# Kernel optimization log

Hardware: AMD Instinct MI355X
Metric: run time of the kernel (lower is better)

## Reference

```python
import math, functools
import jax, jax.numpy as jnp
from jax import lax
import numpy as np

D_MODEL = 1024
BATCH = 8
SEQ = 2048
DEPTH = 2

GRID_W = 64
CTX_LEN = 256
N_EVEN = (DEPTH + 1) // 2
N_ODD = DEPTH // 2
D_FF = 2816
FFN_RES = 0.5
N_MOD = 9
EPS = 1e-6
ROPE_THETA = 10000.0
Q_BLOCK = 128
CHUNK = 64

MLA_HEADS = 8
MLA_NOPE = 64
MLA_ROPE = 32
MLA_QK = MLA_NOPE + MLA_ROPE
MLA_V = 64
MLA_Q_RANK = 384
MLA_KV_RANK = 256
MLA_VW = MLA_HEADS * MLA_V

GDN_HEADS = 8
GDN_DK = 64
GDN_DV = 64
GDN_CONV = 5
GDN_QK = GDN_HEADS * GDN_DK
GDN_VW = GDN_HEADS * GDN_DV

GLA_HEADS = 4
GLA_DK = 64
GLA_DV = 128
GLA_RANK = 16
GLA_TAU = 16.0
GLA_QK = GLA_HEADS * GLA_DK
GLA_VW = GLA_HEADS * GLA_DV

SWA_HEADS = 8
SWA_KV_HEADS = 2
SWA_DH = 64
SWA_WINDOW = 128
SWA_QW = SWA_HEADS * SWA_DH
SWA_KW = SWA_KV_HEADS * SWA_DH

EVEN_SPLITS = (MLA_Q_RANK, MLA_KV_RANK, MLA_ROPE, GDN_QK, GDN_QK, GDN_VW,
               GDN_HEADS, GDN_HEADS, GDN_HEADS, GDN_HEADS, GDN_VW)
ODD_SPLITS = (GLA_QK, GLA_QK, GLA_VW, GLA_RANK, GLA_RANK, GLA_VW, SWA_QW, SWA_KW, SWA_KW)
EVEN_IN = sum(EVEN_SPLITS)
ODD_IN = sum(ODD_SPLITS)
MIX_EVEN = MLA_VW + GDN_VW
MIX_ODD = GLA_VW + SWA_QW

F32 = jnp.float32


def rms_norm(x, g):
    x32 = x.astype(F32)
    y = x32 * lax.rsqrt(jnp.mean(x32 * x32, axis=-1, keepdims=True) + EPS)
    return (y * g.astype(F32)).astype(x.dtype)


def l2_norm(x):
    x32 = x.astype(F32)
    return (x32 * lax.rsqrt(jnp.sum(x32 * x32, axis=-1, keepdims=True) + EPS)).astype(x.dtype)


def modulate(h, shift, scale):
    return h * (1 + scale) + shift


def split_cols(z, sizes):
    return jnp.split(z, [int(s) for s in np.cumsum(sizes)[:-1]], axis=-1)


def swiglu(h, w_gate, w_up, w_down):
    return (jax.nn.silu(h @ w_gate) * (h @ w_up)) @ w_down


def ffn_half_step(x, g, shift, scale, gate, w_gate, w_up, w_down):
    h = modulate(rms_norm(x, g), shift, scale)
    return x + FFN_RES * gate * swiglu(h, w_gate, w_up, w_down)


def axial_rope_tables(rows, rot_dim):
    t = jnp.arange(rows * GRID_W)
    row = (t // GRID_W).astype(F32)
    col = (t % GRID_W).astype(F32)
    n_freq = rot_dim // 4
    inv = ROPE_THETA ** (-jnp.arange(n_freq, dtype=F32) / n_freq)
    ang = jnp.concatenate([row[:, None] * inv, col[:, None] * inv], axis=-1)
    return jnp.cos(ang), jnp.sin(ang)


def apply_rope(x, cos, sin):
    x1, x2 = jnp.split(x.astype(F32), 2, axis=-1)
    c, s = cos[None, :, None, :], sin[None, :, None, :]
    return jnp.concatenate([x1 * c - x2 * s, x1 * s + x2 * c], axis=-1).astype(x.dtype)


def centred_depthwise_conv(x, w):
    k_w, ch = w.shape
    return lax.conv_general_dilated(x, w[:, None, :].astype(x.dtype), window_strides=(1,),
                                    padding=[(k_w // 2, k_w // 2)],
                                    dimension_numbers=('NWC', 'WIO', 'NWC'),
                                    feature_group_count=ch)


def dense_attention(q, k, v, scale):
    b, n, h, dq = q.shape
    nb = n // Q_BLOCK
    qb = jnp.moveaxis(q.reshape(b, nb, Q_BLOCK, h, dq), 1, 0)

    def block(qi):
        s = jnp.einsum('bqhd,bkhd->bhqk', qi, k, preferred_element_type=F32) * scale
        p = jax.nn.softmax(s, axis=-1).astype(v.dtype)
        return jnp.einsum('bhqk,bkhd->bqhd', p, v, preferred_element_type=F32).astype(q.dtype)

    o = lax.map(block, qb)
    return jnp.moveaxis(o, 0, 1).reshape(b, n, h, v.shape[-1])


def sink_attention(q, k, v, sink, scale):
    b, n, h, dh = q.shape
    g = k.shape[2]
    r = h // g
    qg = q.reshape(b, n, g, r, dh)
    s = jnp.einsum('bqgrd,bkgd->bgrqk', qg, k, preferred_element_type=F32) * scale
    s_sink = jnp.broadcast_to(sink.astype(F32).reshape(1, g, r, 1, 1), s.shape[:-1] + (1,))
    p = jax.nn.softmax(jnp.concatenate([s, s_sink], axis=-1), axis=-1)[..., :-1].astype(v.dtype)
    o = jnp.einsum('bgrqk,bkgd->bqgrd', p, v, preferred_element_type=F32)
    return o.reshape(b, n, h, dh).astype(q.dtype)


def banded_window_attention(q, k, v, k_ctx, v_ctx, sink, scale):
    b, n, h, dh = q.shape
    g = k.shape[2]
    r = h // g
    w = SWA_WINDOW
    nb = n // w
    qb = q.reshape(b, nb, w, g, r, dh)

    def band(t):
        tp = jnp.pad(t, ((0, 0), (w, w), (0, 0), (0, 0))).reshape(b, nb + 2, w, g, dh)
        return jnp.concatenate([tp[:, :-2], tp[:, 1:-1], tp[:, 2:]], axis=2)

    kb, vb = band(k), band(v)
    s_band = jnp.einsum('bnqgrd,bnkgd->bngrqk', qb, kb, preferred_element_type=F32) * scale
    s_ctx = jnp.einsum('bnqgrd,bcgd->bngrqc', qb, k_ctx, preferred_element_type=F32) * scale
    qi = jnp.arange(w)[:, None]
    kr = jnp.arange(3 * w)[None, :]
    kpos = jnp.arange(nb)[:, None, None] * w - w + kr
    rel = kr - qi
    valid = (rel >= 0) & (rel <= 2 * w) & (kpos >= 0) & (kpos < n)
    s_band = jnp.where(valid[None, :, None, None], s_band, -jnp.inf)
    s_sink = jnp.broadcast_to(sink.astype(F32).reshape(1, 1, g, r, 1, 1), s_band.shape[:-1] + (1,))
    p = jax.nn.softmax(jnp.concatenate([s_band, s_ctx, s_sink], axis=-1), axis=-1).astype(v.dtype)
    n_band = 3 * w
    o = (jnp.einsum('bngrqk,bnkgd->bnqgrd', p[..., :n_band], vb, preferred_element_type=F32)
         + jnp.einsum('bngrqc,bcgd->bnqgrd', p[..., n_band:n_band + k_ctx.shape[1]], v_ctx,
                      preferred_element_type=F32))
    return o.reshape(b, n, h, dh).astype(q.dtype)


def to_chunks(t):
    b, n, h = t.shape[:3]
    t = t.reshape(b, n // CHUNK, CHUNK, h, *t.shape[3:])
    return jnp.moveaxis(t, (1, 3), (0, 2))


def from_chunks(t):
    t = jnp.moveaxis(t, (0, 2), (1, 3))
    return t.reshape(t.shape[0], t.shape[1] * t.shape[2], t.shape[3], t.shape[4])


def gated_delta_chunked(q, k, v, g, beta, s0):
    dt = v.dtype
    q, k, v, g, beta = (to_chunks(t.astype(F32)) for t in (q, k, v, g, beta))
    gc = jnp.cumsum(g, axis=-1)
    idx = jnp.arange(CHUNK)
    incl = idx[:, None] >= idx[None, :]
    strict = idx[:, None] > idx[None, :]
    decay = jnp.exp(jnp.where(incl, gc[..., :, None] - gc[..., None, :], -jnp.inf))
    a = jnp.where(strict, beta[..., :, None] * jnp.einsum('nbhid,nbhjd->nbhij', k, k) * decay, 0.0)
    t_mat = a + jnp.eye(CHUNK, dtype=F32)
    solve = functools.partial(lax.linalg.triangular_solve, left_side=True, lower=True, unit_diagonal=True)
    u = solve(t_mat, v * beta[..., None])
    w = solve(t_mat, k * (beta * jnp.exp(gc))[..., None])
    qk = jnp.einsum('nbhid,nbhjd->nbhij', q, k) * decay
    q_dec = q * jnp.exp(gc)[..., None]
    k_dec = k * jnp.exp(gc[..., -1:] - gc)[..., None]
    g_last = jnp.exp(gc[..., -1])

    def step(s, xs):
        u_i, w_i, qk_i, qd_i, kd_i, gl_i = xs
        v_new = u_i - jnp.einsum('bhcd,bhde->bhce', w_i, s)
        o = jnp.einsum('bhcd,bhde->bhce', qd_i, s) + jnp.einsum('bhij,bhje->bhie', qk_i, v_new)
        s = s * gl_i[..., None, None] + jnp.einsum('bhcd,bhce->bhde', kd_i, v_new)
        return s, o

    s_fin, o = lax.scan(step, s0, (u, w, qk, q_dec, k_dec, g_last))
    return from_chunks(o).astype(dt), s_fin


def gla_chunked(q, k, v, log_a, s0):
    dt = v.dtype
    q, k, v, log_a = (to_chunks(t.astype(F32)) for t in (q, k, v, log_a))
    bc = jnp.cumsum(log_a, axis=-2)
    idx = jnp.arange(CHUNK)
    incl = idx[:, None] >= idx[None, :]
    q_dec = q * jnp.exp(bc)
    attn = jnp.where(incl, jnp.einsum('nbhid,nbhjd->nbhij', q_dec, k * jnp.exp(-bc)), 0.0)
    o_intra = jnp.einsum('nbhij,nbhje->nbhie', attn, v)
    b_last = bc[..., -1, :]
    k_dec = k * jnp.exp(b_last[..., None, :] - bc)

    def step(s, xs):
        qd_i, kd_i, v_i, bl_i = xs
        o = jnp.einsum('bhcd,bhde->bhce', qd_i, s)
        s = s * jnp.exp(bl_i)[..., :, None] + jnp.einsum('bhcd,bhce->bhde', kd_i, v_i)
        return s, o

    s_fin, o_inter = lax.scan(step, s0, (q_dec, k_dec, v, b_last))
    return from_chunks(o_intra + o_inter).astype(dt), s_fin


def bidir_prefix_scan(scan_fn, ctx_f, lat_f, ctx_b, lat_b, s0, ctx_out):
    flip = lambda t: jnp.flip(t, axis=1)
    oc_f, sc_f = scan_fn(*ctx_f, s0)
    ol_f, _ = scan_fn(*lat_f, sc_f)
    oc_b, sc_b = scan_fn(*[flip(t) for t in ctx_b], s0)
    ol_b, _ = scan_fn(*[flip(t) for t in lat_b], sc_b)
    o_lat = ol_f + flip(ol_b)
    o_ctx = oc_f + flip(oc_b) if ctx_out else None
    return o_lat, o_ctx


def mla_gdn_mixer(xn, hn, w_in, q_a_norm, w_q_up, kv_a_norm, w_kv_up, q_norm, k_norm,
                  conv_w, a_log, dt_bias, out_norm, w_out, rope, ctx_out):
    b = xn.shape[0]
    zx = split_cols(xn @ w_in, EVEN_SPLITS)
    zh = split_cols(hn @ w_in, EVEN_SPLITS)

    def mla_proj(z, rope_tab):
        cq, ckv, kr = z[0], z[1], z[2]
        n = cq.shape[1]
        q = (rms_norm(cq, q_a_norm) @ w_q_up).reshape(b, n, MLA_HEADS, MLA_QK)
        kv = (rms_norm(ckv, kv_a_norm) @ w_kv_up).reshape(b, n, MLA_HEADS, MLA_NOPE + MLA_V)
        k_nope, v = kv[..., :MLA_NOPE], kv[..., MLA_NOPE:]
        k = jnp.concatenate([k_nope, jnp.broadcast_to(kr[:, :, None, :], (b, n, MLA_HEADS, MLA_ROPE))], axis=-1)
        q, k = rms_norm(q, q_norm), rms_norm(k, k_norm)
        if rope_tab is not None:
            q = jnp.concatenate([q[..., :MLA_NOPE], apply_rope(q[..., MLA_NOPE:], *rope_tab)], axis=-1)
            k = jnp.concatenate([k[..., :MLA_NOPE], apply_rope(k[..., MLA_NOPE:], *rope_tab)], axis=-1)
        return q, k, v
# ... rest of the reference not shown
```

## Files before the change

### kernel.hip

```cpp
#include <hip/hip_runtime.h>
#include <hip/hip_cooperative_groups.h>
#include <cstdio>
namespace cg = cooperative_groups;

#define DI __device__ __forceinline__
typedef unsigned short u16;
typedef short bf16x8 __attribute__((ext_vector_type(8)));
typedef float f32x16 __attribute__((ext_vector_type(16)));
typedef unsigned u32x4 __attribute__((ext_vector_type(4)));
typedef float f32x2 __attribute__((ext_vector_type(2)));
typedef float f32x4v __attribute__((ext_vector_type(4)));
#define LAS3 __attribute__((address_space(3)))
#define MFMA(a, b, c) __builtin_amdgcn_mfma_f32_32x32x16_bf16((a), (b), (c), 0, 0, 0)

constexpr int D = 1024, NB = 8, SEQ = 2048, CTXL = 256;
constexpr int LAT = NB * SEQ, NCTX = NB * CTXL, T = LAT + NCTX;
constexpr int DFF = 2816;
constexpr int EVEN_IN = 2752, EVEN_PAD = 2816, ODD_IN = 2336, ODD_PAD = 2432;
constexpr float EPS = 1e-6f;
constexpr float LOG2E = 1.4426950408889634f;
constexpr int NTHR = 256;
constexpr int SMEM_BYTES = 81920;

constexpr size_t OFF_WGU = 0;
// ... 387 lines not shown
        float* rp = (grow < LAT ? g.xres + (size_t)grow * 1024 : g.hres + (size_t)(grow - LAT) * 1024) + n0 + c4;
        f32x4v x4 = *(const f32x4v*)rp;
        x4 += (m4 * a4) * g.coef;
        *(f32x4v*)rp = x4;
      }
      __syncthreads();
    }
  } else {
    u16* es = (u16*)smem;
#pragma unroll
    for (int mi = 0; mi < MI; ++mi)
#pragma unroll
      for (int ni = 0; ni < 2; ++ni)
#pragma unroll
        for (int i = 0; i < 16; ++i) {
          const int lrow = wm * (32 * MI) + mi * 32 + (i & 3) + 8 * (i >> 2) + 4 * hh;
          const int col = n0 + wn * 64 + ni * 32 + r;
          const float v = acc[mi][ni][i];
          es[lrow * 128 + wn * 64 + ni * 32 + r] = f2bf(v);
          if (g.side != nullptr && col >= g.slo && col < g.slo + 32) g.side[(size_t)(m0 + lrow) * 32 + col - g.slo] = v;
        }
    __syncthreads();
#pragma unroll
    for (int j = 0; j < 4 * MI; ++j) {
      const int lrow = (tid >> 4) + 16 * j, ch = tid & 15;
      const int col = n0 + ch * 8;
      if (col < g.nreal) *(u32x4*)(g.o16 + (size_t)(m0 + lrow) * g.ldo + col) = *(const u32x4*)(es + lrow * 128 + ch * 8);
    }
    __syncthreads();
  }
}

template <int EPI, int MI>
DI void gemm_phase(const GemmDesc& g, char* smem, int vb, int nvb) {
  const bool xm = (nvb & 7) == 0 && (g.nM & 7) == 0;
  const int xcd = vb & 7;
  const int mPer = xm ? (g.nM >> 3) : g.nM;
  const int PM = (mPer % 9 == 0) ? 9 : ((mPer & 7) == 0 ? 8 : ((mPer % 6) == 0 ? 6 : mPer));
  const int per = PM * g.nN;
  const int local = mPer * g.nN;
  const int start = xm ? (vb >> 3) : vb, step = xm ? (nvb >> 3) : nvb;
  const int mbase = xm ? xcd * mPer : 0;
  for (int q = start; q < local; q += step) {
    const int mg = q / per;
    const int rem = q - mg * per;
    const int tn = rem / PM;
    const int tm = mbase + mg * PM + (rem - tn * PM);
    gemm_tile<EPI, MI>(g, tm, tn, smem);
  }
}
template <int EPI>
DI void gemm_auto(GemmDesc& g, int M, char* smem, int vb, int nvb) {
  if (M == T) { g.nM = T / 192; gemm_phase<EPI, 3>(g, smem, vb, nvb); }
  else { g.nM = M / 128; gemm_phase<EPI, 2>(g, smem, vb, nvb); }
}

DI GemmDesc gemm_simple(const u16* A, int lda, const u16* Bt, int K, int M, int Npad) {
  GemmDesc g;
  g.A0 = A; g.lda0 = lda; g.kstep0 = 64; g.ksplit = 1 << 20; g.A1 = A; g.lda1 = lda;
  g.Bt = Bt; g.K = K; g.nM = M / 128; g.nN = Npad / 128;
  g.o16 = nullptr; g.ldo = 0; g.nreal = 0; g.side = nullptr; g.slo = 0;
  g.xres = nullptr; g.hres = nullptr; g.mod = nullptr; g.gidx = 0; g.coef = 0.f;
  return g;
}

DI void mla_finalize(const P& p, char* smem, int vb, int nvb) {
  const int tid_ = get_tid();
  const int lane = tid_ & 63, wave = tid_ >> 6;
  const u16* z = (const u16*)(p.ws + OFF_REGB);
  u16* Q = (u16*)(p.ws + OFF_QB);
  u16* Kb = (u16*)(p.ws + OFF_KB);
  u16* KV = (u16*)(p.ws + OFF_REGA);
  float* sq = (float*)smem + wave * 1824;
  float* skv = sq + 768;
  float* skr = skv + 1024;
  const int h = lane >> 3, sub = lane & 7;
  const float QSCALE = 0.10206207261596575f * LOG2E;
  float qn[12], kn[12];
#pragma unroll
  for (int j = 0; j < 12; ++j) { qn[j] = p.ev_q_norm[sub + 8 * j]; kn[j] = p.ev_k_norm[sub + 8 * j]; }
  for (int t = vb * 4 + wave; t < T; t += nvb * 4) {
    float f[8];
    {
      uint4 v = *(const uint4*)(Q + (size_t)t * 768 + lane * 8);
      unpack8(v, f);
#pragma unroll
      for (int j = 0; j < 8; ++j) sq[lane * 8 + j] = f[j];
      if (lane < 32) {
        v = *(const uint4*)(Q + (size_t)t * 768 + (lane + 64) * 8);
        unpack8(v, f);
#pragma unroll
        for (int j = 0; j < 8; ++j) sq[(lane + 64) * 8 + j] = f[j];
      }
    }
    uint4 kv0 = *(const uint4*)(KV + (size_t)t * 1024 + lane * 8);
    uint4 kv1 = *(const uint4*)(KV + (size_t)t * 1024 + (lane + 64) * 8);
    unpack8(kv0, f);
#pragma unroll
    for (int j = 0; j < 8; ++j) skv[lane * 8 + j] = f[j];
    unpack8(kv1, f);
#pragma unroll
    for (int j = 0; j < 8; ++j) skv[(lane + 64) * 8 + j] = f[j];
    if (lane < 32) skr[lane] = bf2f(z[(size_t)t * EVEN_IN + 640 + lane]);
    float ssq = 0.f, sskv = 0.f;
    if (lane < 48) {
      uint4 v = *(const uint4*)(z + (size_t)t * EVEN_IN + lane * 8);
// ... 220 lines not shown
    _Pragma("unroll") for (int j = 0; j < 2; ++j) {                                                   \
      const int c = tid + 256 * j, key = c >> 3, dc = c & 7;                                          \
      u16* vb = Vt + buf_ * 64 * VSTR + (dc * 8) * VSTR + key;                                        \
      const unsigned w0 = rv[j].x, w1 = rv[j].y, w2 = rv[j].z, w3 = rv[j].w;                          \
      vb[0 * VSTR] = (u16)(w0 & 0xffff); vb[1 * VSTR] = (u16)(w0 >> 16);                              \
      vb[2 * VSTR] = (u16)(w1 & 0xffff); vb[3 * VSTR] = (u16)(w1 >> 16);                              \
      vb[4 * VSTR] = (u16)(w2 & 0xffff); vb[5 * VSTR] = (u16)(w2 >> 16);                              \
      vb[6 * VSTR] = (u16)(w3 & 0xffff); vb[7 * VSTR] = (u16)(w3 >> 16);                              \
    }                                                                                                 \
  }
  f32x16 o[2];
#pragma unroll
  for (int a = 0; a < 2; ++a)
#pragma unroll
    for (int i = 0; i < 16; ++i) o[a][i] = 0.f;
  float m = -INFINITY, lsum = 0.f;
  A_LOADG(0);
  A_STORES(0);
  __syncthreads();
  for (int it = 0; it < nt; ++it) {
    const int buf = it & 1;
    if (it + 1 < nt) A_LOADG(it + 1);
    f32x16 s[2];
#pragma unroll
    for (int mt = 0; mt < 2; ++mt) {
#pragma unroll
      for (int i = 0; i < 16; ++i) s[mt][i] = 0.f;
      const u16* kb = Ks + buf * 64 * KSTR + (mt * 32 + r) * KSTR + hh * 8;
#pragma unroll
      for (int ks = 0; ks < NKS; ++ks) {
        const bf16x8 a = *(const bf16x8*)(kb + ks * 16);
        s[mt] = MFMA(a, bq[ks], s[mt]);
      }
    }
    if (SWA && it >= 4) {
      const int kpos0 = (kt_lo + it - 4) * 64;
      const int qpos = qpos0 + wave * 32 + r;
#pragma unroll
      for (int mt = 0; mt < 2; ++mt)
#pragma unroll
        for (int i = 0; i < 16; ++i) {
          const int kpos = kpos0 + mt * 32 + (i & 3) + 8 * (i >> 2) + 4 * hh;
          const int dlt = kpos - qpos;
          if (dlt > 128 || dlt < -128) s[mt][i] = -INFINITY;
        }
    }
    float mx = -INFINITY;
#pragma unroll
    for (int mt = 0; mt < 2; ++mt)
#pragma unroll
      for (int i = 0; i < 16; ++i) mx = fmaxf(mx, s[mt][i]);
    mx = fmaxf(mx, __shfl_xor(mx, 32));
    const float mnew = fmaxf(m, mx);
    const float alpha = __builtin_amdgcn_exp2f(m - mnew);
    m = mnew;
    float psum = 0.f;
#pragma unroll
    for (int mt = 0; mt < 2; ++mt)
#pragma unroll
      for (int i = 0; i < 16; ++i) {
        const float pv = __builtin_amdgcn_exp2f(s[mt][i] - mnew);
        s[mt][i] = pv;
        psum += pv;
      }
    lsum = lsum * alpha + psum;
#pragma unroll
    for (int a = 0; a < 2; ++a)
#pragma unroll
      for (int i = 0; i < 16; ++i) o[a][i] *= alpha;
#pragma unroll
    for (int mt = 0; mt < 2; ++mt)
#pragma unroll
      for (int sx = 0; sx < 2; ++sx) {
        uint4 pu;
        pu.x = pack2(s[mt][8 * sx + 0], s[mt][8 * sx + 1]);
        pu.y = pack2(s[mt][8 * sx + 2], s[mt][8 * sx + 3]);
        pu.z = pack2(s[mt][8 * sx + 4], s[mt][8 * sx + 5]);
        pu.w = pack2(s[mt][8 * sx + 6], s[mt][8 * sx + 7]);
        const bf16x8 pfv = __builtin_bit_cast(bf16x8, pu);
#pragma unroll
        for (int dt = 0; dt < 2; ++dt) {
          const u16* vp = Vt + buf * 64 * VSTR + (dt * 32 + r) * VSTR + mt * 32 + 16 * sx + 4 * hh;
          const uint2 v0 = *(const uint2*)(vp);
          const uint2 v1 = *(const uint2*)(vp + 8);
          const uint4 vu = make_uint4(v0.x, v0.y, v1.x, v1.y);
          o[dt] = MFMA(__builtin_bit_cast(bf16x8, vu), pfv, o[dt]);
        }
      }
    if (it + 1 < nt) A_STORES(buf ^ 1);
    __syncthreads();
  }
  float l = lsum + __shfl_xor(lsum, 32);
  if (SWA) l += __builtin_amdgcn_exp2f(sink2 - m);
  const float inv = 1.f / l;
  u16* op = O + (size_t)(qrow0 + wave * 32 + r) * ldo + ooff;
#pragma unroll
  for (int dt = 0; dt < 2; ++dt)
#pragma unroll
    for (int g4 = 0; g4 < 4; ++g4) {
      uint2 w;
      w.x = pack2(o[dt][4 * g4 + 0] * inv, o[dt][4 * g4 + 1] * inv);
      w.y = pack2(o[dt][4 * g4 + 2] * inv, o[dt][4 * g4 + 3] * inv);
      *(uint2*)(op + dt * 32 + 8 * g4 + 4 * hh) = w;
    }
}

DI void gdn_chain(const P& p, int cid, char* smem) {
  const int eb = cid & 1, chn = cid >> 1;
  const int dir = chn >> 6, b = (chn >> 3) & 7, h = chn & 7;
  float* qs = (float*)smem;
  float* ks = qs + 4096;
  float* vs = ks + 4096;
  float* ob = vs + 2048;
  float* ps = ob + 2048;
  float* cw = ps + 256;
  u16* Qb = (u16*)(cw + 800);
  u16* Kb16 = Qb + 64 * 72;
  u16* CT = Kb16 + 64 * 72;
  u16* ST0 = CT + 32 * 72;
  float* gcs = (float*)(ST0 + 32 * 72);
  const int tid = get_tid(), lane = tid & 63, wave = tid >> 6;
  const u16* z = (const u16*)(p.ws + OFF_REGB);
  const float* side = (const float*)(p.ws + OFF_SIDE);
  u16* od = (u16*)(p.ws + OFF_ODIR) + (size_t)dir * T * 512;
  __syncthreads();
  for (int i = tid; i < 800; i += NTHR) {
    const int j = i / 160, cc = i % 160;
    const int chi = cc < 64 ? h * 64 + cc : (cc < 128 ? 512 + h * 64 + (cc - 64) : 1024 + h * 64 + eb * 32 + (cc - 128));
    cw[i] = p.ev_conv[j * 1536 + chi];
  }
  const float Aexp = __expf(p.ev_a_log[dir * 8 + h]);
  const float dtb = p.ev_dt_bias[dir * 8 + h];
  __builtin_amdgcn_s_setprio(3);
  f32x2 S[4];
#pragma unroll
  for (int i = 0; i < 4; ++i) S[i] = (f32x2){0.f, 0.f};
  const int dl = lane & 7, ec = wave * 8 + (lane >> 3);
  const int pp = tid >> 2, qd = tid & 3;
  __syncthreads();
  for (int seg = 0; seg < 2; ++seg) {
    const int len = seg == 0 ? CTXL : SEQ;
    const int base = seg == 0 ? LAT + b * CTXL : b * SEQ;
    for (int c = 0; c < len / 64; ++c) {
      {
        const int pos = c * 64 + pp;
        const int tau = dir ? len - 1 - pos : pos;
        float aq[16], ak[16], av[8];
#pragma unroll
        for (int i = 0; i < 16; ++i) { aq[i] = 0.f; ak[i] = 0.f; }
#pragma unroll
        for (int i = 0; i < 8; ++i) av[i] = 0.f;
#pragma unroll
        for (int j = 0; j < 5; ++j) {
          const int tt = tau + j - 2;
          if (tt >= 0 && tt < len) {
            const u16* zr = z + (size_t)(base + tt) * EVEN_IN + h * 64;
            float f[16];
            unpack8(*(const uint4*)(zr + 672 + qd * 16), f); unpack8(*(const uint4*)(zr + 672 + qd * 16 + 8), f + 8);
#pragma unroll
            for (int i = 0; i < 16; ++i) aq[i] += cw[j * 160 + qd * 16 + i] * f[i];
            unpack8(*(const uint4*)(zr + 1184 + qd * 16), f); unpack8(*(const uint4*)(zr + 1184 + qd * 16 + 8), f + 8);
#pragma unroll
            for (int i = 0; i < 16; ++i) ak[i] += cw[j * 160 + 64 + qd * 16 + i] * f[i];
            unpack8(*(const uint4*)(zr + 1696 + eb * 32 + qd * 8), f);
#pragma unroll
            for (int i = 0; i < 8; ++i) av[i] += cw[j * 160 + 128 + qd * 8 + i] * f[i];
          }
        }
        float sq2 = 0.f, sk2 = 0.f;
#pragma unroll
        for (int i = 0; i < 16; ++i) {
          aq[i] = silu_f(aq[i]); ak[i] = silu_f(ak[i]);
          sq2 += aq[i] * aq[i]; sk2 += ak[i] * ak[i];
        }
        sq2 = quad_sum(sq2);
        sk2 = quad_sum(sk2);
        const float rq = rsqrtf(sq2 + EPS) * 0.125f, rk = rsqrtf(sk2 + EPS);
#pragma unroll
        for (int i = 0; i < 16; ++i) { aq[i] *= rq; ak[i] *= rk; }
#pragma unroll
        for (int i = 0; i < 4; ++i) {
          *(float4*)(qs + pp * 64 + qd * 16 + i * 4) = make_float4(aq[4 * i], aq[4 * i + 1], aq[4 * i + 2], aq[4 * i + 3]);
          *(float4*)(ks + pp * 64 + qd * 16 + i * 4) = make_float4(ak[4 * i], ak[4 * i + 1], ak[4 * i + 2], ak[4 * i + 3]);
        }
        {
          u32x4 wq0, wq1, wk0, wk1;
          wq0.x = pack2(aq[0], aq[1]); wq0.y = pack2(aq[2], aq[3]); wq0.z = pack2(aq[4], aq[5]); wq0.w = pack2(aq[6], aq[7]);
          wq1.x = pack2(aq[8], aq[9]); wq1.y = pack2(aq[10], aq[11]); wq1.z = pack2(aq[12], aq[13]); wq1.w = pack2(aq[14], aq[15]);
          wk0.x = pack2(ak[0], ak[1]); wk0.y = pack2(ak[2], ak[3]); wk0.z = pack2(ak[4], ak[5]); wk0.w = pack2(ak[6], ak[7]);
          wk1.x = pack2(ak[8], ak[9]); wk1.y = pack2(ak[10], ak[11]); wk1.z = pack2(ak[12], ak[13]); wk1.w = pack2(ak[14], ak[15]);
          *(u32x4*)(Qb + pp * 72 + qd * 16) = wq0; *(u32x4*)(Qb + pp * 72 + qd * 16 + 8) = wq1;
          *(u32x4*)(Kb16 + pp * 72 + qd * 16) = wk0; *(u32x4*)(Kb16 + pp * 72 + qd * 16 + 8) = wk1;
        }
        *(float4*)(vs + pp * 32 + qd * 8) = make_float4(silu_f(av[0]), silu_f(av[1]), silu_f(av[2]), silu_f(av[3]));
        *(float4*)(vs + pp * 32 + qd * 8 + 4) = make_float4(silu_f(av[4]), silu_f(av[5]), silu_f(av[6]), silu_f(av[7]));
        float gsame = 0.f, kk = 0.f, g21 = 0.f;
#pragma unroll
        for (int i = 0; i < 16; ++i) {
          const float kp = __builtin_bit_cast(float, __builtin_amdgcn_mov_dpp(__builtin_bit_cast(int, ak[i]), 0x114, 0xF, 0xF, true));
          gsame += aq[i] * ak[i];
          kk += kp * ak[i];
          g21 += aq[i] * kp;
        }
        gsame = quad_sum(gsame);
        kk = quad_sum(kk);
        g21 = quad_sum(g21);
        if (qd == 0) {
          const float za = side[(size_t)(base + tau) * 32 + dir * 8 + h];
          const float zb = side[(size_t)(base + tau) * 32 + 16 + dir * 8 + h];
          const float gl_ = -Aexp * softplus_f(za + dtb);
          gcs[pp] = gl_;
          const float av_ = __expf(gl_);
          const float bv_ = sigmoid_f(zb);
          float* pr = ps + (pp >> 1) * 8;
          if (pp & 1) { pr[2] = av_; pr[3] = bv_; pr[4] = kk; pr[6] = g21; pr[7] = gsame; }
          else { pr[0] = av_; pr[1] = bv_; pr[5] = gsame; }
        }
      }
      __syncthreads();
      {
        u32x4 ws_;
        ws_.x = pack2(S[0].x, S[0].y); ws_.y = pack2(S[1].x, S[1].y); ws_.z = pack2(S[2].x, S[2].y); ws_.w = pack2(S[3].x, S[3].y);
        *(u32x4*)(ST0 + ec * 72 + dl * 8) = ws_;
        if (wave == 0) {
          float gv = gcs[lane];
#pragma unroll
          for (int off = 1; off < 64; off <<= 1) {
            const float tv = __shfl_up(gv, off);
            if (lane >= off) gv += tv;
          }
          gcs[lane] = gv;
        }
      }
#define GDN_LOAD2(M, X)                                                                     \
  X##k1a = *(const f32x4v*)(ks + (2 * (M)) * 64 + dl * 8); X##k1b = *(const f32x4v*)(ks + (2 * (M)) * 64 + dl * 8 + 4);         \
  X##k2a = *(const f32x4v*)(ks + (2 * (M) + 1) * 64 + dl * 8); X##k2b = *(const f32x4v*)(ks + (2 * (M) + 1) * 64 + dl * 8 + 4); \
  X##v1 = vs[(2 * (M)) * 32 + ec]; X##v2 = vs[(2 * (M) + 1) * 32 + ec];                      \
  X##s0 = *(const f32x4v*)(ps + (M) * 8); X##s1 = *(const f32x4v*)(ps + (M) * 8 + 4);        \
  __builtin_amdgcn_sched_barrier(0);
#define GDN_DOT(VA, VB, OUT)                                                                \
  {                                                                                         \
    f32x2 d_ = VA.xy * S[0] + VA.zw * S[1];                                                 \
    d_ += VB.xy * S[2] + VB.zw * S[3];                                                      \
    OUT = d_.x + d_.y;                                                                      \
  }
#define GDN_STEP2(MM, X)                                                                    \
  {                                                                                         \
    const float a1 = X##s0.x, b1 = X##s0.y, a2 = X##s0.z, b2 = X##s0.w;                     \
    const float kk = X##s1.x;                                                               \
    float p1, p2;                                                                           \
    GDN_DOT(X##k1a, X##k1b, p1) GDN_DOT(X##k2a, X##k2b, p2)                                 \
    p1 = row8_sum(p1); p2 = row8_sum(p2);                                                   \
    const float c1 = b1 * (X##v1 - a1 * p1);                                                \
    const float c2 = b2 * (X##v2 - a2 * (a1 * p2 + kk * c1));                               \
    const float a21 = a2 * a1, w1 = a2 * c1;                                                \
    const f32x2 A2 = (f32x2){a21, a21}, W1 = (f32x2){w1, w1}, C2 = (f32x2){c2, c2};          \
    S[0] = A2 * S[0] + X##k1a.xy * W1 + X##k2a.xy * C2;                                     \
    S[1] = A2 * S[1] + X##k1a.zw * W1 + X##k2a.zw * C2;                                     \
    S[2] = A2 * S[2] + X##k1b.xy * W1 + X##k2b.xy * C2;                                     \
    S[3] = A2 * S[3] + X##k1b.zw * W1 + X##k2b.zw * C2;                                     \
    if (dl == 0) *(unsigned*)(CT + ec * 72 + 2 * (MM)) = pack2(c1, c2);                     \
    __builtin_amdgcn_sched_barrier(0);                                                      \
  }
      f32x4v Ak1a, Ak1b, Ak2a, Ak2b, As0, As1;
      f32x4v Bk1a, Bk1b, Bk2a, Bk2b, Bs0, Bs1;
      float Av1, Av2, Bv1, Bv2;
      GDN_LOAD2(0, A)
      for (int m0 = 0; m0 < 32; m0 += 4) {
        GDN_LOAD2(m0 + 1, B) GDN_STEP2(m0, A)
        GDN_LOAD2(m0 + 2, A) GDN_STEP2(m0 + 1, B)
        GDN_LOAD2(m0 + 3, B) GDN_STEP2(m0 + 2, A)
        GDN_LOAD2(m0 + 4, A) GDN_STEP2(m0 + 3, B)
      }
      __syncthreads();
      if (wave < 2) {
        const int r = lane & 31, hh = lane >> 5, it = wave;
        const float gci = gcs[it * 32 + r];
        const float egi = __expf(gci);
        bf16x8 bqr[4], bqd[4];
#pragma unroll
        for (int ks = 0; ks < 4; ++ks) {
          const u32x4 raw = *(const u32x4*)(Qb + (it * 32 + r) * 72 + ks * 16 + hh * 8);
          bqr[ks] = __builtin_bit_cast(bf16x8, raw);
          u32x4 sc;
          sc.x = pack2(bflo(raw.x) * egi, bfhi(raw.x) * egi); sc.y = pack2(bflo(raw.y) * egi, bfhi(raw.y) * egi);
          sc.z = pack2(bflo(raw.z) * egi, bfhi(raw.z) * egi); sc.w = pack2(bflo(raw.w) * egi, bfhi(raw.w) * egi);
          bqd[ks] = __builtin_bit_cast(bf16x8, sc);
        }
        f32x16 o;
#pragma unroll
        for (int i = 0; i < 16; ++i) o[i] = 0.f;
#pragma unroll
        for (int ks = 0; ks < 4; ++ks) {
          const bf16x8 a = *(const bf16x8*)(ST0 + r * 72 + ks * 16 + hh * 8);
          o = MFMA(a, bqd[ks], o);
        }
        for (int jt = 0; jt <= it; ++jt) {
          f32x16 sT;
#pragma unroll
          for (int i = 0; i < 16; ++i) sT[i] = 0.f;
#pragma unroll
          for (int ks = 0; ks < 4; ++ks) {
            const bf16x8 a = *(const bf16x8*)(Kb16 + (jt * 32 + r) * 72 + ks * 16 + hh * 8);
            sT = MFMA(a, bqr[ks], sT);
          }
#pragma unroll
          for (int i = 0; i < 16; ++i) {
            const int jl = (i & 3) + 8 * (i >> 2) + 4 * hh;
            const bool valid = (jt < it) || (jl <= r);
            const float dec = valid ? __expf(gci - gcs[jt * 32 + jl]) : 0.f;
            sT[i] *= dec;
          }
#pragma unroll
          for (int sx = 0; sx < 2; ++sx) {
            u32x4 pu;
            pu.x = pack2(sT[8 * sx + 0], sT[8 * sx + 1]); pu.y = pack2(sT[8 * sx + 2], sT[8 * sx + 3]);
            pu.z = pack2(sT[8 * sx + 4], sT[8 * sx + 5]); pu.w = pack2(sT[8 * sx + 6], sT[8 * sx + 7]);
            const u16* vp = CT + r * 72 + jt * 32 + 16 * sx + 4 * hh;
            const uint2 va = *(const uint2*)(vp);
            const uint2 vb2 = *(const uint2*)(vp + 8);
            const u32x4 vu = {va.x, va.y, vb2.x, vb2.y};
            o = MFMA(__builtin_bit_cast(bf16x8, vu), __builtin_bit_cast(bf16x8, pu), o);
          }
        }
        const int pos = c * 64 + it * 32 + r;
        const int tau = dir ? len - 1 - pos : pos;
        u16* op = od + (size_t)(base + tau) * 512 + h * 64 + eb * 32;
#pragma unroll
        for (int g4 = 0; g4 < 4; ++g4) {
          uint2 w;
          w.x = pack2(o[4 * g4 + 0], o[4 * g4 + 1]);
          w.y = pack2(o[4 * g4 + 2], o[4 * g4 + 3]);
          *(uint2*)(op + 8 * g4 + 4 * hh) = w;
        }
      }
      __syncthreads();
    }
  }
  __builtin_amdgcn_s_setprio(0);
}

DI void gla_chain(const P& p, int cid, char* smem) {
  const int e4 = cid & 3, chn = cid >> 2;
  const int dir = chn >> 5, b = (chn >> 2) & 7, h = chn & 3;
  float* qs = (float*)smem;
  float* ks = qs + 4096;
  float* as = ks + 4096;
  float* vs = as + 4096;
  float* ob = vs + 2048;
  const int tid = get_tid(), lane = tid & 63, wave = tid >> 6;
  const u16* z = (const u16*)(p.ws + OFF_REGB);
  const float* alpha = dir == 0 ? (const float*)(p.ws + OFF_KB + (size_t)T * 128 * 2)
                                : (const float*)(p.ws + OFF_REGA + (size_t)LAT * 512 * 2);
  u16* od = (u16*)(p.ws + OFF_ODIR) + (size_t)dir * T * 512;
  __builtin_amdgcn_s_setprio(3);
  f32x2 S[4];
#pragma unroll
  for (int i = 0; i < 4; ++i) S[i] = (f32x2){0.f, 0.f};
  const int dl = lane & 7, ec = wave * 8 + (lane >> 3);
  const int pp = tid >> 2, qd = tid & 3;
  __syncthreads();
  for (int seg = 0; seg < 2; ++seg) {
    const int len = seg == 0 ? CTXL : SEQ;
    const int base = seg == 0 ? LAT + b * CTXL : b * SEQ;
    for (int c = 0; c < len / 64; ++c) {
      {
        const int pos = c * 64 + pp;
        const int tau = dir ? len - 1 - pos : pos;
        const u16* zr = z + (size_t)(base + tau) * ODD_IN;
        float f[16];
        unpack8(*(const uint4*)(zr + h * 64 + qd * 16), f); unpack8(*(const uint4*)(zr + h * 64 + qd * 16 + 8), f + 8);
#pragma unroll
        for (int i = 0; i < 4; ++i)
          *(float4*)(qs + pp * 64 + qd * 16 + i * 4) =
              make_float4(f[4 * i] * 0.125f, f[4 * i + 1] * 0.125f, f[4 * i + 2] * 0.125f, f[4 * i + 3] * 0.125f);
        unpack8(*(const uint4*)(zr + 256 + h * 64 + qd * 16), f); unpack8(*(const uint4*)(zr + 256 + h * 64 + qd * 16 + 8), f + 8);
#pragma unroll
        for (int i = 0; i < 4; ++i)
          *(float4*)(ks + pp * 64 + qd * 16 + i * 4) = make_float4(f[4 * i], f[4 * i + 1], f[4 * i + 2], f[4 * i + 3]);
        const float* ar = alpha + (size_t)(base + tau) * 256 + h * 64 + qd * 16;
#pragma unroll
        for (int i = 0; i < 4; ++i) *(float4*)(as + pp * 64 + qd * 16 + i * 4) = *(const float4*)(ar + i * 4);
        unpack8(*(const uint4*)(zr + 512 + h * 128 + e4 * 32 + qd * 8), f);
        *(float4*)(vs + pp * 32 + qd * 8) = make_float4(f[0], f[1], f[2], f[3]);
        *(float4*)(vs + pp * 32 + qd * 8 + 4) = make_float4(f[4], f[5], f[6], f[7]);
      }
      __syncthreads();
// ... 293 lines not shown
    const unsigned gen = old / nloc;
    if (old + 1u == (gen + 1u) * nloc) {
      __builtin_amdgcn_fence(__ATOMIC_RELEASE, "agent");
      asm volatile("s_waitcnt vmcnt(0)" ::: "memory");
      const unsigned og = xb_add(&bar[XB_TOP], 1u);
      const unsigned tg = og / nx;
      if (og + 1u == (tg + 1u) * nx) xb_add(&bar[XB_TOPGEN], 1u);
      else XB_SPIN(xb_ld(&bar[XB_TOPGEN]) == tg, bar);
      __builtin_amdgcn_fence(__ATOMIC_ACQUIRE, "agent");
      xb_add(&bar[XB_XGEN(b.x)], 1u);
      asm volatile("s_waitcnt vmcnt(0)" ::: "memory");
    } else {
      XB_SPIN(xb_ld(&bar[XB_XGEN(b.x)]) == gen, bar);
      __builtin_amdgcn_fence(__ATOMIC_ACQUIRE, "agent");
      asm volatile("s_waitcnt vmcnt(0)" ::: "memory");
    }
  }
  __syncthreads();
}

DI void ffn_phases(const P& p, XcdBarrier& xb, int layer, int s, int M, char* smem, int vb, int nvb) {
  char* ws = p.ws;
  {
    GemmDesc g = gemm_simple((const u16*)(ws + OFF_REGA), 1024, (const u16*)(ws + OFF_WGU) + (size_t)s * 5632 * 1024,
                             1024, M, 5632);
    g.o16 = (u16*)(ws + OFF_REGB); g.ldo = DFF;
    gemm_auto<EPI_SWIGLU>(g, M, smem, vb, nvb);
  }
  xcd_barrier(xb);
  {
    GemmDesc g = gemm_simple((const u16*)(ws + OFF_REGB), DFF, (const u16*)(ws + OFF_WDN) + (size_t)s * 1024 * 2816,
                             DFF, M, 1024);
    g.xres = p.out; g.hres = (float*)(ws + OFF_RH);
    g.mod = (const float*)(ws + OFF_MODS) + (size_t)layer * 9 * 9216;
    g.gidx = s == 0 ? 2 : 8; g.coef = 0.5f;
    gemm_auto<EPI_RES>(g, M, smem, vb, nvb);
  }
  xcd_barrier(xb);
}

__global__ void __launch_bounds__(NTHR, 2) mega(P p) {
  extern __shared__ __attribute__((aligned(16))) char smem[];
  cg::grid_group grid = cg::this_grid();
  const int vb = blockIdx.x, nvb = gridDim.x;
  char* ws = p.ws;
  XcdBarrier xb = xcd_barrier_post((unsigned*)(ws + OFF_BAR), gridDim.x, true);
  const bool subgrid = nvb >= 512;
  XcdBarrier xb2 = xcd_barrier_post((unsigned*)(ws + OFF_BAR) + 4096, gridDim.x - 256, subgrid && vb >= 256);
  if (p.ws == nullptr) grid.sync();

  mods_phase(p, smem, vb, nvb);
  __syncthreads();
  convert_weights(p, 0, smem, vb, nvb, 0);
  convert_weights(p, 0, smem, vb, nvb, 1);
  xcd_barrier(xb);

  for (int layer = 0; layer < 2; ++layer) {
    const bool ctx_out = layer == 0;
    if (layer == 1) convert_weights(p, 1, smem, vb, nvb, 0);
    normmod_phase(p, layer, 0, T, layer == 0, vb, nvb);
    xcd_barrier(xb);
    ffn_phases(p, xb, layer, 0, T, smem, vb, nvb);
    normmod_phase(p, layer, 1, T, false, vb, nvb);
    xcd_barrier(xb);
    {
      GemmDesc g = gemm_simple((const u16*)(ws + OFF_REGA), 1024, (const u16*)(ws + OFF_WIN), 1024, T,
                               layer == 0 ? EVEN_PAD : ODD_PAD);
      g.o16 = (u16*)(ws + OFF_REGB);
      g.ldo = layer == 0 ? EVEN_IN : ODD_IN;
      g.nreal = g.ldo;
      g.side = (float*)(ws + OFF_SIDE);
      g.slo = layer == 0 ? 2208 : 1024;
      gemm_auto<EPI_STORE>(g, T, smem, vb, nvb);
    }
    xcd_barrier(xb);
    if (layer == 0) {
      const bool split0 = subgrid;
      const int svb = split0 ? vb - 256 : vb, snvb = split0 ? nvb - 256 : nvb;
      if (!split0 || vb < 256)
        for (int cid = vb; cid < 256; cid += (split0 ? 256 : nvb)) gdn_chain(p, cid, smem);
      __syncthreads();
      if (!split0 || vb >= 256) {
        XcdBarrier& bs = split0 ? xb2 : xb;
        {
          GemmDesc g = gemm_simple((const u16*)(ws + OFF_REGB), EVEN_IN, (const u16*)(ws + OFF_WQUP), 384, T, 768);
          g.o16 = (u16*)(ws + OFF_QB); g.ldo = 768; g.nreal = 768;
          gemm_auto<EPI_STORE>(g, T, smem, svb, snvb);
          GemmDesc g2 = gemm_simple((const u16*)(ws + OFF_REGB) + 384, EVEN_IN, (const u16*)(ws + OFF_WKVUP), 256, T, 1024);
          g2.o16 = (u16*)(ws + OFF_REGA); g2.ldo = 1024; g2.nreal = 1024;
          gemm_auto<EPI_STORE>(g2, T, smem, svb, snvb);
        }
        xcd_barrier(bs);
        mla_finalize(p, smem, svb, snvb);
        xcd_barrier(bs);
        const u16* Q = (const u16*)(ws + OFF_QB);
        const u16* Kb = (const u16*)(ws + OFF_KB);
        const u16* KV = (const u16*)(ws + OFF_REGA);
        for (int it = svb; it < 1024 + 128; it += snvb) {
          if (it < 1024) {
            const int b = it >> 7, h = (it >> 4) & 7, qt = it & 15;
            attn_item<96, false>(Q, 768, h * 96, Kb, 768, h * 96, KV, 1024, h * 128 + 64, b * SEQ + qt * 128, qt * 128,
                                 LAT + b * CTXL, b * SEQ, 0, 32, 0.f, (u16*)(ws + OFF_QB), 768, h * 96, smem);
          } else {
            const int j = it - 1024;
            const int b = j >> 4, h = (j >> 1) & 7, qt = j & 1;
            attn_item<96, false>(Q, 768, h * 96, Kb, 768, h * 96, KV, 1024, h * 128 + 64, LAT + b * CTXL + qt * 128, 0,
                                 LAT + b * CTXL, b * SEQ, 0, 0, 0.f, (u16*)(ws + OFF_QB), 768, h * 96, smem);
          }
        }
      }
      xcd_barrier(xb);
      scan_post(p, 0, vb, nvb);
      xcd_barrier(xb);
      {
        GemmDesc g = gemm_simple((const u16*)(ws + OFF_QB), 768, (const u16*)(ws + OFF_WOUT), 1024, T, 1024);
        g.kstep0 = 96; g.ksplit = 8; g.A1 = (const u16*)(ws + OFF_ODIR); g.lda1 = 512;
        g.xres = p.out; g.hres = (float*)(ws + OFF_RH);
        g.mod = (const float*)(ws + OFF_MODS); g.gidx = 5; g.coef = 1.f;
        gemm_auto<EPI_RES>(g, T, smem, vb, nvb);
      }
      xcd_barrier(xb);
    } else {
      swa_finalize(p, smem, vb, nvb);
      xcd_barrier(xb);
      const bool split1 = nvb >= 256;
      if (!split1 || vb < 128)
        for (int cid = vb; cid < 128; cid += (split1 ? 128 : nvb)) gla_chain_mfma(p, cid, smem);
      __syncthreads();
      if (!split1 || vb >= 128)
      {
        const u16* Q = (const u16*)(ws + OFF_QB);
        const u16* Kb = (const u16*)(ws + OFF_KB);
        const u16* z = (const u16*)(ws + OFF_REGB);
        for (int it = (split1 ? vb - 128 : vb); it < 1024; it += (split1 ? nvb - 128 : nvb)) {
          const int b = it >> 7, h = (it >> 4) & 7, qt = it & 15;
          const int g2 = h >> 2;
          const int q0 = qt * 128;
          const int lo = (q0 - 128 < 0 ? 0 : q0 - 128) >> 6;
          const int hi = (q0 + 256 > SEQ ? SEQ : q0 + 256) >> 6;
          attn_item<64, true>(Q, 512, h * 64, Kb, 128, g2 * 64, z, ODD_IN, 2208 + g2 * 64, b * SEQ + q0, q0,
                              LAT + b * CTXL, b * SEQ, lo, hi, p.od_sink[h] * LOG2E, (u16*)(ws + OFF_REGA), 512, h * 64,
                              smem);
        }
        __syncthreads();
        convert_weights(p, 1, smem, split1 ? vb - 128 : vb, split1 ? nvb - 128 : nvb, 1);
      }
      xcd_barrier(xb);
      scan_post(p, 1, vb, nvb);
      xcd_barrier(xb);
      {
        GemmDesc g = gemm_simple((const u16*)(ws + OFF_ODIR), 512, (const u16*)(ws + OFF_WOUT), 1024, LAT, 1024);
        g.kstep0 = 64; g.ksplit = 8; g.A1 = (const u16*)(ws + OFF_REGA); g.lda1 = 512;
        g.xres = p.out; g.hres = (float*)(ws + OFF_RH);
        g.mod = (const float*)(ws + OFF_MODS) + (size_t)9 * 9216; g.gidx = 5; g.coef = 1.f;
        gemm_auto<EPI_RES>(g, LAT, smem, vb, nvb);
      }
      xcd_barrier(xb);
    }
    const int M2 = ctx_out ? T : LAT;
    normmod_phase(p, layer, 2, M2, false, vb, nvb);
    xcd_barrier(xb);
    ffn_phases(p, xb, layer, 1, M2, smem, vb, nvb);
// ... 33 lines not shown
```

Measured before the change: 3.205 ms.

## Fuse GDN output into recurrence, skip unchanged softmax rescale, defer weight conversion

The GDN chain no longer builds a bf16 chunk copy of Q/K and a per-chunk MFMA intra-chunk output pass. Instead it computes each output directly inside the serial recurrence via extra q dot-products against the state, with closed-form corrections. Attention skips the alpha rescale when no lane's running max changed. The second weight conversion moves from the prologue into the MLA subgrid's idle tail, and a LAT-sized GEMM path with 3-row tiles is added. These trade tensor-core work in GDN for more scalar FMA in the serial loop.

After: 3.194 ms. Within noise of the previous version (-0.4%).

```diff
diff --git a/kernel.hip b/kernel.hip
--- a/kernel.hip
+++ b/kernel.hip
@@ -463,6 +463,7 @@
 template <int EPI>
 DI void gemm_auto(GemmDesc& g, int M, char* smem, int vb, int nvb) {
   if (M == T) { g.nM = T / 192; gemm_phase<EPI, 3>(g, smem, vb, nvb); }
+  else if (M == LAT) { g.nM = 86; gemm_phase<EPI, 3>(g, smem, vb, nvb); }
   else { g.nM = M / 128; gemm_phase<EPI, 2>(g, smem, vb, nvb); }
 }
 
@@ -789,7 +790,8 @@
       for (int i = 0; i < 16; ++i) mx = fmaxf(mx, s[mt][i]);
     mx = fmaxf(mx, __shfl_xor(mx, 32));
     const float mnew = fmaxf(m, mx);
-    const float alpha = __builtin_amdgcn_exp2f(m - mnew);
+    const bool chg = __ballot(mnew > m) != 0ull;
+    const float alpha = chg ? __builtin_amdgcn_exp2f(m - mnew) : 1.f;
     m = mnew;
     float psum = 0.f;
 #pragma unroll
@@ -800,11 +802,14 @@
         s[mt][i] = pv;
         psum += pv;
       }
-    lsum = lsum * alpha + psum;
-#pragma unroll
-    for (int a = 0; a < 2; ++a)
-#pragma unroll
-      for (int i = 0; i < 16; ++i) o[a][i] *= alpha;
+    if (chg) {
+      lsum *= alpha;
+#pragma unroll
+      for (int a = 0; a < 2; ++a)
+#pragma unroll
+        for (int i = 0; i < 16; ++i) o[a][i] *= alpha;
+    }
+    lsum += psum;
 #pragma unroll
     for (int mt = 0; mt < 2; ++mt)
 #pragma unroll
@@ -851,11 +856,6 @@
   float* ob = vs + 2048;
   float* ps = ob + 2048;
   float* cw = ps + 256;
-  u16* Qb = (u16*)(cw + 800);
-  u16* Kb16 = Qb + 64 * 72;
-  u16* CT = Kb16 + 64 * 72;
-  u16* ST0 = CT + 32 * 72;
-  float* gcs = (float*)(ST0 + 32 * 72);
   const int tid = get_tid(), lane = tid & 63, wave = tid >> 6;
   const u16* z = (const u16*)(p.ws + OFF_REGB);
   const float* side = (const float*)(p.ws + OFF_SIDE);
@@ -920,15 +920,6 @@
           *(float4*)(qs + pp * 64 + qd * 16 + i * 4) = make_float4(aq[4 * i], aq[4 * i + 1], aq[4 * i + 2], aq[4 * i + 3]);
           *(float4*)(ks + pp * 64 + qd * 16 + i * 4) = make_float4(ak[4 * i], ak[4 * i + 1], ak[4 * i + 2], ak[4 * i + 3]);
         }
-        {
-          u32x4 wq0, wq1, wk0, wk1;
-          wq0.x = pack2(aq[0], aq[1]); wq0.y = pack2(aq[2], aq[3]); wq0.z = pack2(aq[4], aq[5]); wq0.w = pack2(aq[6], aq[7]);
-          wq1.x = pack2(aq[8], aq[9]); wq1.y = pack2(aq[10], aq[11]); wq1.z = pack2(aq[12], aq[13]); wq1.w = pack2(aq[14], aq[15]);
-          wk0.x = pack2(ak[0], ak[1]); wk0.y = pack2(ak[2], ak[3]); wk0.z = pack2(ak[4], ak[5]); wk0.w = pack2(ak[6], ak[7]);
-          wk1.x = pack2(ak[8], ak[9]); wk1.y = pack2(ak[10], ak[11]); wk1.z = pack2(ak[12], ak[13]); wk1.w = pack2(ak[14], ak[15]);
-          *(u32x4*)(Qb + pp * 72 + qd * 16) = wq0; *(u32x4*)(Qb + pp * 72 + qd * 16 + 8) = wq1;
-          *(u32x4*)(Kb16 + pp * 72 + qd * 16) = wk0; *(u32x4*)(Kb16 + pp * 72 + qd * 16 + 8) = wk1;
-        }
         *(float4*)(vs + pp * 32 + qd * 8) = make_float4(silu_f(av[0]), silu_f(av[1]), silu_f(av[2]), silu_f(av[3]));
         *(float4*)(vs + pp * 32 + qd * 8 + 4) = make_float4(silu_f(av[4]), silu_f(av[5]), silu_f(av[6]), silu_f(av[7]));
         float gsame = 0.f, kk = 0.f, g21 = 0.f;
@@ -945,9 +936,7 @@
         if (qd == 0) {
           const float za = side[(size_t)(base + tau) * 32 + dir * 8 + h];
           const float zb = side[(size_t)(base + tau) * 32 + 16 + dir * 8 + h];
-          const float gl_ = -Aexp * softplus_f(za + dtb);
-          gcs[pp] = gl_;
-          const float av_ = __expf(gl_);
+          const float av_ = __expf(-Aexp * softplus_f(za + dtb));
           const float bv_ = sigmoid_f(zb);
           float* pr = ps + (pp >> 1) * 8;
           if (pp & 1) { pr[2] = av_; pr[3] = bv_; pr[4] = kk; pr[6] = g21; pr[7] = gsame; }
@@ -955,23 +944,11 @@
         }
       }
       __syncthreads();
-      {
-        u32x4 ws_;
-        ws_.x = pack2(S[0].x, S[0].y); ws_.y = pack2(S[1].x, S[1].y); ws_.z = pack2(S[2].x, S[2].y); ws_.w = pack2(S[3].x, S[3].y);
-        *(u32x4*)(ST0 + ec * 72 + dl * 8) = ws_;
-        if (wave == 0) {
-          float gv = gcs[lane];
-#pragma unroll
-          for (int off = 1; off < 64; off <<= 1) {
-            const float tv = __shfl_up(gv, off);
-            if (lane >= off) gv += tv;
-          }
-          gcs[lane] = gv;
-        }
-      }
 #define GDN_LOAD2(M, X)                                                                     \
   X##k1a = *(const f32x4v*)(ks + (2 * (M)) * 64 + dl * 8); X##k1b = *(const f32x4v*)(ks + (2 * (M)) * 64 + dl * 8 + 4);         \
   X##k2a = *(const f32x4v*)(ks + (2 * (M) + 1) * 64 + dl * 8); X##k2b = *(const f32x4v*)(ks + (2 * (M) + 1) * 64 + dl * 8 + 4); \
+  X##q1a = *(const f32x4v*)(qs + (2 * (M)) * 64 + dl * 8); X##q1b = *(const f32x4v*)(qs + (2 * (M)) * 64 + dl * 8 + 4);         \
+  X##q2a = *(const f32x4v*)(qs + (2 * (M) + 1) * 64 + dl * 8); X##q2b = *(const f32x4v*)(qs + (2 * (M) + 1) * 64 + dl * 8 + 4); \
   X##v1 = vs[(2 * (M)) * 32 + ec]; X##v2 = vs[(2 * (M) + 1) * 32 + ec];                      \
   X##s0 = *(const f32x4v*)(ps + (M) * 8); X##s1 = *(const f32x4v*)(ps + (M) * 8 + 4);        \
   __builtin_amdgcn_sched_barrier(0);
@@ -981,95 +958,42 @@
     d_ += VB.xy * S[2] + VB.zw * S[3];                                                      \
     OUT = d_.x + d_.y;                                                                      \
   }
-#define GDN_STEP2(MM, X)                                                                    \
+#define GDN_STEP2(U, X)                                                                     \
   {                                                                                         \
     const float a1 = X##s0.x, b1 = X##s0.y, a2 = X##s0.z, b2 = X##s0.w;                     \
-    const float kk = X##s1.x;                                                               \
-    float p1, p2;                                                                           \
+    const float kk = X##s1.x, g11 = X##s1.y, g21 = X##s1.z, g22 = X##s1.w;                  \
+    float p1, p2, r1, r2;                                                                   \
     GDN_DOT(X##k1a, X##k1b, p1) GDN_DOT(X##k2a, X##k2b, p2)                                 \
-    p1 = row8_sum(p1); p2 = row8_sum(p2);                                                   \
+    GDN_DOT(X##q1a, X##q1b, r1) GDN_DOT(X##q2a, X##q2b, r2)                                 \
+    p1 = row8_sum(p1); p2 = row8_sum(p2); r1 = row8_sum(r1); r2 = row8_sum(r2);             \
     const float c1 = b1 * (X##v1 - a1 * p1);                                                \
+    const float o1 = a1 * r1 + g11 * c1;                                                    \
     const float c2 = b2 * (X##v2 - a2 * (a1 * p2 + kk * c1));                               \
+    const float o2 = a2 * (a1 * r2 + g21 * c1) + g22 * c2;                                  \
     const float a21 = a2 * a1, w1 = a2 * c1;                                                \
     const f32x2 A2 = (f32x2){a21, a21}, W1 = (f32x2){w1, w1}, C2 = (f32x2){c2, c2};          \
     S[0] = A2 * S[0] + X##k1a.xy * W1 + X##k2a.xy * C2;                                     \
     S[1] = A2 * S[1] + X##k1a.zw * W1 + X##k2a.zw * C2;                                     \
     S[2] = A2 * S[2] + X##k1b.xy * W1 + X##k2b.xy * C2;                                     \
     S[3] = A2 * S[3] + X##k1b.zw * W1 + X##k2b.zw * C2;                                     \
-    if (dl == 0) *(unsigned*)(CT + ec * 72 + 2 * (MM)) = pack2(c1, c2);                     \
+    myo = (dl == 2 * (U)) ? o1 : myo;                                                       \
+    myo = (dl == 2 * (U) + 1) ? o2 : myo;                                                   \
     __builtin_amdgcn_sched_barrier(0);                                                      \
   }
-      f32x4v Ak1a, Ak1b, Ak2a, Ak2b, As0, As1;
-      f32x4v Bk1a, Bk1b, Bk2a, Bk2b, Bs0, Bs1;
+      f32x4v Ak1a, Ak1b, Ak2a, Ak2b, Aq1a, Aq1b, Aq2a, Aq2b, As0, As1;
+      f32x4v Bk1a, Bk1b, Bk2a, Bk2b, Bq1a, Bq1b, Bq2a, Bq2b, Bs0, Bs1;
       float Av1, Av2, Bv1, Bv2;
       GDN_LOAD2(0, A)
-      for (int m0 = 0; m0 < 32; m0 += 4) {
-        GDN_LOAD2(m0 + 1, B) GDN_STEP2(m0, A)
-        GDN_LOAD2(m0 + 2, A) GDN_STEP2(m0 + 1, B)
-        GDN_LOAD2(m0 + 3, B) GDN_STEP2(m0 + 2, A)
-        GDN_LOAD2(m0 + 4, A) GDN_STEP2(m0 + 3, B)
-      }
-      __syncthreads();
-      if (wave < 2) {
-        const int r = lane & 31, hh = lane >> 5, it = wave;
-        const float gci = gcs[it * 32 + r];
-        const float egi = __expf(gci);
-        bf16x8 bqr[4], bqd[4];
-#pragma unroll
-        for (int ks = 0; ks < 4; ++ks) {
-          const u32x4 raw = *(const u32x4*)(Qb + (it * 32 + r) * 72 + ks * 16 + hh * 8);
-          bqr[ks] = __builtin_bit_cast(bf16x8, raw);
-          u32x4 sc;
-          sc.x = pack2(bflo(raw.x) * egi, bfhi(raw.x) * egi); sc.y = pack2(bflo(raw.y) * egi, bfhi(raw.y) * egi);
-          sc.z = pack2(bflo(raw.z) * egi, bfhi(raw.z) * egi); sc.w = pack2(bflo(raw.w) * egi, bfhi(raw.w) * egi);
-          bqd[ks] = __builtin_bit_cast(bf16x8, sc);
-        }
-        f32x16 o;
-#pragma unroll
-        for (int i = 0; i < 16; ++i) o[i] = 0.f;
-#pragma unroll
-        for (int ks = 0; ks < 4; ++ks) {
-          const bf16x8 a = *(const bf16x8*)(ST0 + r * 72 + ks * 16 + hh * 8);
-          o = MFMA(a, bqd[ks], o);
-        }
-        for (int jt = 0; jt <= it; ++jt) {
-          f32x16 sT;
-#pragma unroll
-          for (int i = 0; i < 16; ++i) sT[i] = 0.f;
-#pragma unroll
-          for (int ks = 0; ks < 4; ++ks) {
-            const bf16x8 a = *(const bf16x8*)(Kb16 + (jt * 32 + r) * 72 + ks * 16 + hh * 8);
-            sT = MFMA(a, bqr[ks], sT);
-          }
-#pragma unroll
-          for (int i = 0; i < 16; ++i) {
-            const int jl = (i & 3) + 8 * (i >> 2) + 4 * hh;
-            const bool valid = (jt < it) || (jl <= r);
-            const float dec = valid ? __expf(gci - gcs[jt * 32 + jl]) : 0.f;
-            sT[i] *= dec;
-          }
-#pragma unroll
-          for (int sx = 0; sx < 2; ++sx) {
-            u32x4 pu;
-            pu.x = pack2(sT[8 * sx + 0], sT[8 * sx + 1]); pu.y = pack2(sT[8 * sx + 2], sT[8 * sx + 3]);
-            pu.z = pack2(sT[8 * sx + 4], sT[8 * sx + 5]); pu.w = pack2(sT[8 * sx + 6], sT[8 * sx + 7]);
-            const u16* vp = CT + r * 72 + jt * 32 + 16 * sx + 4 * hh;
-            const uint2 va = *(const uint2*)(vp);
-            const uint2 vb2 = *(const uint2*)(vp + 8);
-            const u32x4 vu = {va.x, va.y, vb2.x, vb2.y};
-            o = MFMA(__builtin_bit_cast(bf16x8, vu), __builtin_bit_cast(bf16x8, pu), o);
-          }
-        }
-        const int pos = c * 64 + it * 32 + r;
+      for (int t0 = 0; t0 < 64; t0 += 8) {
+        float myo = 0.f;
+        const int m0 = t0 >> 1;
+        GDN_LOAD2(m0 + 1, B) GDN_STEP2(0, A)
+        GDN_LOAD2(m0 + 2, A) GDN_STEP2(1, B)
+        GDN_LOAD2(m0 + 3, B) GDN_STEP2(2, A)
+        GDN_LOAD2(m0 + 4, A) GDN_STEP2(3, B)
+        const int pos = c * 64 + t0 + dl;
         const int tau = dir ? len - 1 - pos : pos;
-        u16* op = od + (size_t)(base + tau) * 512 + h * 64 + eb * 32;
-#pragma unroll
-        for (int g4 = 0; g4 < 4; ++g4) {
-          uint2 w;
-          w.x = pack2(o[4 * g4 + 0], o[4 * g4 + 1]);
-          w.y = pack2(o[4 * g4 + 2], o[4 * g4 + 3]);
-          *(uint2*)(op + 8 * g4 + 4 * hh) = w;
-        }
+        od[(size_t)(base + tau) * 512 + h * 64 + eb * 32 + ec] = f2bf(myo);
       }
       __syncthreads();
     }
@@ -1469,7 +1393,6 @@
   mods_phase(p, smem, vb, nvb);
   __syncthreads();
   convert_weights(p, 0, smem, vb, nvb, 0);
-  convert_weights(p, 0, smem, vb, nvb, 1);
   xcd_barrier(xb);
 
   for (int layer = 0; layer < 2; ++layer) {
@@ -1525,6 +1448,8 @@
                                  LAT + b * CTXL, b * SEQ, 0, 0, 0.f, (u16*)(ws + OFF_QB), 768, h * 96, smem);
           }
         }
+        __syncthreads();
+        convert_weights(p, 0, smem, svb, snvb, 1);
       }
       xcd_barrier(xb);
       scan_post(p, 0, vb, nvb);
```
